# Optimization experiments

Measured on AMD Instinct MI355X. Metric: run time of the kernel, lower is better.

## Reference

```python
import math
import jax
import jax.numpy as jnp
from jax import lax
import numpy as np

D_MODEL = 1024
BATCH = 4
SEQ = 4096
DEPTH = 4

GRID_W = 64
CTX_LEN = 256
F32 = jnp.float32
EPS = 1e-6
NEG = -1e30
N_MOD = 9
FFN_RESIDUAL = 0.5
D_FF = 256 * math.ceil(8 * D_MODEL / 3 / 256)
HEAD_DIM = 64
A_Q_HEADS = D_MODEL // (2 * HEAD_DIM)
A_KV_HEADS = max(1, A_Q_HEADS // 4)
WINDOW = 128
BLOCK = 128
ROPE_BASE = 10000.0
R_DIM = 64
R_HEADS = D_MODEL // (2 * R_DIM)
R_CHUNK = 128
R_MIN_EXP = 5.0
A_Q_W = A_Q_HEADS * HEAD_DIM
A_KV_W = A_KV_HEADS * HEAD_DIM
R_W = R_HEADS * R_DIM
Q_WIDTHS = (A_Q_W, R_W, R_W)
KV_WIDTHS = (A_KV_W, A_KV_W, R_W, R_W)
Q_SIDE = sum(Q_WIDTHS)
IN_W = Q_SIDE + sum(KV_WIDTHS)
MIX_W = A_Q_W + R_W
HY_EMB = 33
HY_ORDER = 64
HY_SHORT = 3
HY_MAX_DECAY = math.log(1e-2) / 0.3
HY_MIN_DECAY = math.log(1e-2) / 1.5
N_EVEN = (DEPTH + 1) // 2
N_ODD = DEPTH // 2


def rmsnorm(x, g):
    xf = x.astype(F32)
    y = xf * lax.rsqrt(jnp.mean(xf * xf, -1, keepdims=True) + EPS)
    return (y * g.astype(F32)).astype(x.dtype)


def adaln_in(x, g, m, i):
    return rmsnorm(x, g) * (1.0 + m[:, :, 3 * i + 1]) + m[:, :, 3 * i]


def adaln_out(x, y, g, m, i, w):
    return x + w * m[:, :, 3 * i + 2] * rmsnorm(y, g)


def swiglu(h, w_gate, w_up, w_down):
    return (jax.nn.silu(h @ w_gate) * (h @ w_up)) @ w_down


def macaron_half(s, m, i, g_pre, g_post, w_gate, w_up, w_down):
    h = adaln_in(s, g_pre, m, i)
    return adaln_out(s, swiglu(h, w_gate, w_up, w_down), g_post, m, i, FFN_RESIDUAL)


def split_cols(z, widths):
    idx = np.cumsum(widths)[:-1].tolist()
    return jnp.split(z, idx, axis=-1)


def heads(a, d):
    return a.reshape(a.shape[0], a.shape[1], -1, d)


def axial_rope(L):
    n_rows = L // GRID_W
    row = jnp.repeat(jnp.arange(n_rows, dtype=F32), GRID_W)
    col = jnp.tile(jnp.arange(GRID_W, dtype=F32), n_rows)
    nf = HEAD_DIM // 4
    inv = ROPE_BASE ** (-jnp.arange(nf, dtype=F32) / nf)
    ang = jnp.concatenate([row[:, None] * inv, col[:, None] * inv], -1)
    return jnp.cos(ang), jnp.sin(ang)


def line_rope(L, d):
    inv = ROPE_BASE ** (-jnp.linspace(0.0, 1.0, d // 2, dtype=F32))
    ang = jnp.arange(L, dtype=F32)[:, None] * inv
    return jnp.cos(ang), jnp.sin(ang)


def apply_rope(x, cos, sin):
    half = x.shape[-1] // 2
    x1, x2 = x[..., :half], x[..., half:]
    c, s = cos[None, :, None], sin[None, :, None]
    return jnp.concatenate([x1 * c - x2 * s, x1 * s + x2 * c], -1).astype(x.dtype)


def window_attention(q, k, v, kc, vc, sink):
    Bn, L, Hq, dh = q.shape
    G = k.shape[2]
    R = Hq // G
    nb = L // BLOCK
    T = BLOCK
    qb = q.reshape(Bn, nb, T, G, R, dh)
    pad = ((0, 0), (T, T), (0, 0), (0, 0))
    kp = jnp.pad(k, pad).reshape(Bn, nb + 2, T, G, dh)
    vp = jnp.pad(v, pad).reshape(Bn, nb + 2, T, G, dh)
    kb = jnp.concatenate([kp[:, :-2], kp[:, 1:-1], kp[:, 2:]], axis=2)
    vb = jnp.concatenate([vp[:, :-2], vp[:, 1:-1], vp[:, 2:]], axis=2)
    qi = jnp.arange(T)[:, None]
    kj = jnp.arange(3 * T)[None, :]
    kpos = jnp.arange(nb)[:, None, None] * T - T + kj
    valid = (jnp.abs(kj - T - qi) <= WINDOW)[None] & (kpos >= 0) & (kpos < L)
    scale = HEAD_DIM ** -0.5
    s_loc = jnp.einsum('bnqgrd,bnkgd->bngrqk', qb, kb).astype(F32) * scale
    s_loc = jnp.where(valid[None, :, None, None], s_loc, NEG)
    s_ctx = jnp.einsum('bnqgrd,bcgd->bngrqc', qb, kc).astype(F32) * scale
    s_sink = jnp.broadcast_to(sink.astype(F32).reshape(G, R)[None, None, :, :, None, None],
                              s_loc.shape[:-1] + (1,))
    p = jax.nn.softmax(jnp.concatenate([s_loc, s_ctx, s_sink], -1), axis=-1).astype(v.dtype)
    o = (jnp.einsum('bngrqk,bnkgd->bnqgrd', p[..., :3 * T], vb)
         + jnp.einsum('bngrqc,bcgd->bnqgrd', p[..., 3 * T:-1], vc))
    return o.reshape(Bn, L, Hq * dh)


def context_attention(qc, kc, vc, sink):
    Bn, C, Hq, dh = qc.shape
    G = kc.shape[2]
    R = Hq // G
    qg = qc.reshape(Bn, C, G, R, dh)
    s = jnp.einsum('bqgrd,bkgd->bgrqk', qg, kc).astype(F32) * HEAD_DIM ** -0.5
    s_sink = jnp.broadcast_to(sink.astype(F32).reshape(G, R)[None, :, :, None, None], s.shape[:-1] + (1,))
    p = jax.nn.softmax(jnp.concatenate([s, s_sink], -1), axis=-1)[..., :-1].astype(vc.dtype)
    return jnp.einsum('bgrqk,bkgd->bqgrd', p, vc).reshape(Bn, C, Hq * dh)


def retention_chunks(q, k, v, log_g, s0):
    Bn, L, H, _ = q.shape
    dv = v.shape[-1]
    n = L // R_CHUNK
    T = R_CHUNK
    idx = jnp.arange(T, dtype=F32)
    diff = idx[:, None] - idx[None, :]
    d_in = jnp.where(diff[None] >= 0, jnp.exp(jnp.maximum(diff, 0.0)[None] * log_g[:, None, None]), 0.0)
    d_q = jnp.exp((idx + 1.0)[None, :] * log_g[:, None])
    d_k = jnp.exp((T - 1.0 - idx)[None, :] * log_g[:, None])
    d_c = jnp.exp(T * log_g)

    def to_chunks(a):
        return a.astype(F32).reshape(Bn, n, T, H, -1).transpose(1, 0, 3, 2, 4)

    def step(S, inp):
        qi, ki, vi = inp
        att = jnp.einsum('bhtd,bhsd->bhts', qi, ki) * d_in
        o = (jnp.einsum('bhts,bhse->bhte', att, vi)
             + jnp.einsum('bhtd,bhde->bhte', qi, S) * d_q[None, :, :, None])
        S = S * d_c[None, :, None, None] + jnp.einsum('bhsd,bhse->bhde', ki * d_k[None, :, :, None], vi)
        return S, o

    S, o = lax.scan(step, s0, (to_chunks(q), to_chunks(k), to_chunks(v)))
    return o.transpose(1, 0, 3, 2, 4).reshape(Bn, L, H, dv), S


def retention_final_state(k, v, log_g):
    L = k.shape[1]
    w = jnp.exp((L - 1.0 - jnp.arange(L, dtype=F32))[:, None] * log_g[None, :])
    return jnp.einsum('bthd,bthe,th->bhde', k.astype(F32), v.astype(F32), w)


def retention_out(o, g):
    o = o * lax.rsqrt(jnp.mean(o * o, -1, keepdims=True) + EPS)
    return o.reshape(o.shape[0], o.shape[1], -1).astype(g.dtype) * jax.nn.silu(g)


def even_mixer(h, hc, w_in, sink, decay_logit, w_out, rope_a, rope_r, ctx_full):
    lg_f = jax.nn.log_sigmoid(decay_logit[0].astype(F32))
    lg_b = jax.nn.log_sigmoid(decay_logit[1].astype(F32))
    z = h @ w_in
    aq, rq, rg = split_cols(z[..., :Q_SIDE], Q_WIDTHS)
    ak, av, rk, rv = split_cols(z[..., Q_SIDE:], KV_WIDTHS)
    aq = apply_rope(heads(aq, HEAD_DIM), *rope_a)
    ak = apply_rope(heads(ak, HEAD_DIM), *rope_a)
    av = heads(av, HEAD_DIM)
    rq = apply_rope(heads(rq, R_DIM), *rope_r)
    rk = apply_rope(heads(rk, R_DIM), *rope_r) * R_DIM ** -0.5
    rv = heads(rv, R_DIM)
    if ctx_full:
        zc = hc @ w_in
        aqc, rqc, rgc = split_cols(zc[..., :Q_SIDE], Q_WIDTHS)
        akc, avc, rkc, rvc = split_cols(zc[..., Q_SIDE:], KV_WIDTHS)
    else:
        akc, avc, rkc, rvc = split_cols(hc @ w_in[:, Q_SIDE:], KV_WIDTHS)
    akc, avc = heads(akc, HEAD_DIM), heads(avc, HEAD_DIM)
    rkc, rvc = heads(rkc, R_DIM) * R_DIM ** -0.5, heads(rvc, R_DIM)
    if ctx_full:
        aqc, rqc = heads(aqc, HEAD_DIM), heads(rqc, R_DIM)
        zero = jnp.zeros((hc.shape[0], R_HEADS, R_DIM, R_DIM), F32)
        oc_f, s_f = retention_chunks(rqc, rkc, rvc, lg_f, zero)
        oc_b, s_b = retention_chunks(rqc[:, ::-1], rkc[:, ::-1], rvc[:, ::-1], lg_b, zero)
        yc = jnp.concatenate([context_attention(aqc, akc, avc, sink),
                              retention_out(oc_f + oc_b[:, ::-1], rgc)], -1) @ w_out
    else:
        s_f = retention_final_state(rkc, rvc, lg_f)
        s_b = retention_final_state(rkc[:, ::-1], rvc[:, ::-1], lg_b)
        yc = None
    o_f, _ = retention_chunks(rq, rk, rv, lg_f, s_f)
    o_b, _ = retention_chunks(rq[:, ::-1], rk[:, ::-1], rv[:, ::-1], lg_b, s_b)
    a = window_attention(aq, ak, av, akc, avc, sink)
    y = jnp.concatenate([a, retention_out(o_f + o_b[:, ::-1], rg)], -1) @ w_out
    return y, yc


def hyena_filter(L, f0, fb0, f1, fb1, f2, fb2, f3, freq):
    t = jnp.linspace(0.0, 1.0, L, dtype=F32)[:, None]
    bands = (HY_EMB - 1) // 2
    w = 2.0 * math.pi * jnp.arange(L, dtype=F32)[:, None] / L
    f = jnp.linspace(1e-4, bands - 1, bands, dtype=F32)[None]
    z = jnp.concatenate([t, jnp.cos(f * w), -jnp.sin(f * w)], -1)
    fr = freq.astype(F32)
    a = jnp.sin(fr * (z @ f0.astype(F32) + fb0.astype(F32)))
    a = jnp.sin(fr * (a @ f1.astype(F32) + fb1.astype(F32)))
    a = jnp.sin(fr * (a @ f2.astype(F32) + fb2.astype(F32)))
    k = (a @ f3.astype(F32)).reshape(L, 2, D_MODEL)
    deltas = jnp.abs(jnp.linspace(HY_MIN_DECAY, HY_MAX_DECAY, D_MODEL, dtype=F32))
    k = k * jnp.exp(-t * deltas)[:, None, :]
    return k[:, 0], k[:, 1]


def bidir_fftconv(u, k_f, k_b, bias):
    L = u.shape[1]
    k = jnp.concatenate([k_f, jnp.zeros_like(k_f[:1]), k_b[:0:-1]], 0)
    uf = jnp.fft.rfft(u.astype(F32), n=2 * L, axis=1)
    kf = jnp.fft.rfft(k, n=2 * L, axis=0)
    y = jnp.fft.irfft(uf * kf[None], n=2 * L, axis=1)[:, :L]
    return (y + u.astype(F32) * bias.astype(F32)).astype(u.dtype)


def short_conv(z, w, b):
    L = z.shape[1]
    half = HY_SHORT // 2
    zp = jnp.pad(z, ((0, 0), (half, half), (0, 0)))
    return sum(zp[:, i:i + L] * w[i] for i in range(HY_SHORT)) + b


def hyena_mixer(h, w_in, b_in, w_sh, b_sh, f0, fb0, f1, fb1, f2, fb2, f3, freq, bias, w_out):
    L = h.shape[1]
    z = short_conv(h @ w_in + b_in, w_sh, b_sh)
    x0, x1, v = jnp.split(z, 3, axis=-1)
    k_f, k_b = hyena_filter(L, f0, fb0, f1, fb1, f2, fb2, f3, freq)
    y = x0 * bidir_fftconv(v * x1, k_f, k_b, bias)
    return y @ w_out


def setup_inputs(seed: int = 0) -> dict:
    key = jax.random.key(seed)
    ks = iter(jax.random.split(key, 32))
    D = D_MODEL

    def nrm(shape, s):
        return jax.random.normal(next(ks), shape, F32) * s

    expo = jnp.arange(R_HEADS, dtype=F32) + R_MIN_EXP
    decay0 = jnp.log(2.0 ** expo - 1.0)
# ... rest of the reference not shown
```

## Files before the change

### kernel.hip

```cpp
#include <hip/hip_runtime.h>
#include <hip/hip_cooperative_groups.h>
#include <cstdio>
namespace cg = cooperative_groups;

#define LAS __attribute__((address_space(3)))
typedef unsigned short bf16_t;
typedef short bf16x8 __attribute__((ext_vector_type(8)));
typedef short bf16x4 __attribute__((ext_vector_type(4)));
typedef float f32x4 __attribute__((ext_vector_type(4)));
typedef unsigned u32x4 __attribute__((ext_vector_type(4)));

constexpr int D = 1024, NB = 4, SEQ = 4096, CL = 256, TL = NB * SEQ, TC = NB * CL, T = TL + TC, DFF = 2816, INW = 2816, HYW = 3072;
constexpr int NMOD = 9;
constexpr float EPS = 1e-6f;
constexpr int NCH = 34;
constexpr int LDS_BYTES = 144 * 1024;

constexpr size_t SZ_WGU = (size_t)2 * DFF * D * 2, SZ_WD = (size_t)D * DFF * 2, SZ_WIN = (size_t)INW * D * 2, SZ_WOUT = (size_t)D * D * 2, SZ_HWIN = (size_t)HYW * D * 2;
constexpr size_t WS_WGU = 0;
constexpr size_t WS_WD = WS_WGU + 8 * SZ_WGU;
constexpr size_t WS_WIN = WS_WD + 8 * SZ_WD;
constexpr size_t WS_WOUT = WS_WIN + 2 * SZ_WIN;
constexpr size_t WS_HWIN = WS_WOUT + 2 * SZ_WOUT;
constexpr size_t WS_HWOUT = WS_HWIN + 2 * SZ_HWIN;
constexpr size_t WS_MOD = WS_HWOUT + 2 * SZ_WOUT;
constexpr size_t WS_ROPE = WS_MOD + (size_t)4 * 5 * NMOD * D * 4;
constexpr size_t WS_XC = WS_ROPE + (size_t)4 * SEQ * 32 * 4;
constexpr size_t WS_H = WS_XC + (size_t)TC * D * 4;
constexpr size_t WS_BIG = WS_H + (size_t)T * D * 2;
constexpr size_t WS_Y = WS_BIG + (size_t)T * HYW * 2;
constexpr size_t WS_MIX = WS_Y + (size_t)T * D * 4;
constexpr size_t SZ_ST = (size_t)NB * NCH * 8 * 4096 * 4;
constexpr size_t WS_ST = WS_MIX + (size_t)T * D * 2;
constexpr size_t SZ_KF = (size_t)(SEQ + CL) * 2 * D * 4;
constexpr size_t WS_KF = WS_ST + 4 * SZ_ST;
constexpr size_t WS_YP = WS_KF + 2 * SZ_KF;
constexpr size_t WS_BAR = WS_YP + (size_t)4 * TC * D * 4;
constexpr size_t WS_END = WS_BAR + 16384;

struct KP { const float* in[29]; float* out; unsigned char* ws; };
extern __shared__ __attribute__((aligned(16))) unsigned char g_smem[];
constexpr int PTAB_OFF = LDS_BYTES - 512;
__device__ __forceinline__ const float* pin_ld(int k) {
    const unsigned long long v = *(volatile LAS unsigned long long*)((LAS unsigned char*)g_smem + PTAB_OFF + 8 * k);
    const unsigned lo = __builtin_amdgcn_readfirstlane((unsigned)v), hi = __builtin_amdgcn_readfirstlane((unsigned)(v >> 32));
    return (const float*)(((unsigned long long)hi << 32) | lo);
}
struct KQ { float* out; unsigned char* ws; };
__device__ __forceinline__ KQ lq(KQ q) { asm volatile("" : "+s"(q.out), "+s"(q.ws)); return q; }

__device__ __forceinline__ bf16_t f2bf(float f) { unsigned u = __float_as_uint(f); u += 0x7FFFu + ((u >> 16) & 1u); return (bf16_t)(u >> 16); }
__device__ __forceinline__ float bf2f(bf16_t b) { return __uint_as_float(((unsigned)b) << 16); }
__device__ __forceinline__ float silu_f(float x) { return x * __builtin_amdgcn_rcpf(1.0f + __expf(-x)); }
__device__ __forceinline__ int ltid() { int t = threadIdx.x; asm volatile("" : "+v"(t)); return t; }
__device__ __forceinline__ float wave_sum(float v) {
#pragma unroll
    for (int o = 32; o > 0; o >>= 1) v += __shfl_xor(v, o, 64);
    return v;
}


#define XB_TMO      128
#define XB_XCNT(j)  (256  + 64 * (j))
#define XB_XSUB(j)  (1280 + 64 * (j))
#define XB_XGEN(j)  (2304 + 64 * (j))
#define XB_TOP      3328
#define XB_TOPGEN   3392
#define XCD_BAR_WORDS 3456
#define XB_SPIN_CAP (1u << 18)
__device__ __forceinline__ unsigned xb_ld(unsigned* p)              { return __hip_atomic_load(p, __ATOMIC_RELAXED, __HIP_MEMORY_SCOPE_AGENT); }
__device__ __forceinline__ unsigned xb_add(unsigned* p, unsigned v) { return __hip_atomic_fetch_add(p, v, __ATOMIC_RELAXED, __HIP_MEMORY_SCOPE_AGENT); }
// ... 39 lines not shown
            __builtin_amdgcn_fence(__ATOMIC_ACQUIRE, "agent");
            xb_add(&bar[XB_XGEN(x)], 1u);
            asm volatile("s_waitcnt vmcnt(0)" ::: "memory");
        } else {
            XB_SPIN(xb_ld(&bar[XB_XGEN(x)]) == gen, bar);
            __builtin_amdgcn_fence(__ATOMIC_ACQUIRE, "agent");
            asm volatile("s_waitcnt vmcnt(0)" ::: "memory");
        }
    }
    __syncthreads();
}
#define GRID_BAR() xcd_barrier_impl((unsigned*)(p.ws + WS_BAR), (volatile LAS unsigned*)((LAS unsigned char*)smem + LDS_BYTES - 16))

namespace pg8 {
constexpr int BM = 256, BK = 64, HALF = 128, HTB = HALF * BK * 2, STAGE_BYTES = 8 * HTB, NXCD = 8, WGM = 8;
__host__ __device__ __forceinline__ int lds_byte(int r, int c) { const int st = (r >> 4) * 2 + (c >> 5), rr = r & 15, cc = c & 31, ob = rr * 64 + cc * 2; return st * 1024 + (ob ^ (((ob >> 9) & 1) << 5)); }
__host__ __device__ __forceinline__ void stage_rc(int b, int& R, int& C) { const int st = b / 1024, sb = b % 1024, swz = sb ^ (((sb >> 9) & 1) << 5); R = (st >> 1) * 16 + swz / 64; C = (st & 1) * 32 + (swz % 64) / 2; }
__host__ __device__ __forceinline__ int perm32(int rho) { const int n = rho >> 4, i = rho & 15; return 8 * (i >> 2) + 4 * n + (i & 3); }
struct Unit { int pm, pn; };
struct Gemm { const bf16_t* A; const bf16_t* Bt; int M, N, K, ld; };
struct StaticOrder {
    int nM, nN, nwg, G, c;
    __device__ void init(int M, int N, int G_, int c_) { nM = M / BM; nN = N / BM; nwg = nM * nN; G = G_; c = c_; }
    __device__ bool next(int i, Unit& u) const {
        const long Lx = (long)i * G + c; if (Lx >= nwg) return false;
        int wgid = (int)Lx; { const int q = nwg / NXCD, r = nwg % NXCD, xcd = wgid % NXCD, off = wgid / NXCD; wgid = (xcd < r ? xcd * (q + 1) : r * (q + 1) + (xcd - r) * q) + off; }
        const int nig = WGM * nN, gid = wgid / nig, fm = gid * WGM, gsz = (nM - fm) < WGM ? (nM - fm) : WGM;
        u.pm = fm + ((wgid % nig) % gsz); u.pn = (wgid % nig) / gsz; return true;
    }
};
__device__ __forceinline__ unsigned cvt_pk_bf16(float lo, float hi) { unsigned r; asm volatile("v_cvt_pk_bf16_f32 %0, %1, %2" : "=v"(r) : "v"(lo), "v"(hi)); return r; }

struct EpiF32 {
    static constexpr bool PERM = false;
    float* C; int ldc;
    __device__ __forceinline__ void operator()(const f32x4 (&acc)[2][2][4][2], const Unit& u, int wr, int wc, int fr, int fq) const {
        const int row0 = u.pm * BM + wr * 64 + fr, col0 = u.pn * BM + wc * 32 + 4 * fq;
#pragma unroll
        for (int ai = 0; ai < 2; ++ai)
#pragma unroll
            for (int m = 0; m < 4; ++m) { float* rowp = C + (size_t)(row0 + ai * HALF + m * 16) * ldc + col0;
#pragma unroll
                for (int bj = 0; bj < 2; ++bj)
#pragma unroll
                    for (int n = 0; n < 2; ++n) *(f32x4*)(rowp + bj * HALF + n * 16) = acc[ai][bj][m][n]; }
    }
};
struct EpiBf16 {
    static constexpr bool PERM = true;
    bf16_t* O; int ldc; const float* bias;
    __device__ __forceinline__ void operator()(const f32x4 (&acc)[2][2][4][2], const Unit& u, int wr, int wc, int fr, int fq) const {
        const int row0 = u.pm * BM + wr * 64 + fr; const int col0 = u.pn * BM + wc * 32 + 8 * fq;
        f32x4 bv[2][2];
#pragma unroll
        for (int bj = 0; bj < 2; ++bj)
#pragma unroll
            for (int n = 0; n < 2; ++n) bv[bj][n] = bias ? *(const f32x4*)(bias + col0 + bj * HALF + 4 * n) : (f32x4){0.f, 0.f, 0.f, 0.f};
#pragma unroll
        for (int ai = 0; ai < 2; ++ai)
#pragma unroll
            for (int m = 0; m < 4; ++m) { bf16_t* rowp = O + (size_t)(row0 + ai * HALF + m * 16) * ldc + col0;
#pragma unroll
                for (int bj = 0; bj < 2; ++bj) { f32x4 v0 = acc[ai][bj][m][0] + bv[bj][0], v1 = acc[ai][bj][m][1] + bv[bj][1];
                    u32x4 w; w.x = cvt_pk_bf16(v0[0], v0[1]); w.y = cvt_pk_bf16(v0[2], v0[3]); w.z = cvt_pk_bf16(v1[0], v1[1]); w.w = cvt_pk_bf16(v1[2], v1[3]);
                    *(u32x4*)(rowp + bj * HALF) = w; } }
    }
};
struct EpiSwiGLU {
    static constexpr bool PERM = true;
    bf16_t* O; int ldc;
    __device__ __forceinline__ void operator()(const f32x4 (&acc)[2][2][4][2], const Unit& u, int wr, int wc, int fr, int fq) const {
        const int row0 = u.pm * BM + wr * 64 + fr; const int col0 = u.pn * HALF + wc * 32 + 8 * fq;
#pragma unroll
        for (int ai = 0; ai < 2; ++ai)
#pragma unroll
            for (int m = 0; m < 4; ++m) { bf16_t* rowp = O + (size_t)(row0 + ai * HALF + m * 16) * ldc + col0;
                float v[8];
#pragma unroll
                for (int n = 0; n < 2; ++n)
#pragma unroll
                    for (int j = 0; j < 4; ++j) { const float g = acc[ai][0][m][n][j], up = acc[ai][1][m][n][j]; v[n * 4 + j] = silu_f(g) * up; }
                u32x4 w; w.x = cvt_pk_bf16(v[0], v[1]); w.y = cvt_pk_bf16(v[2], v[3]); w.z = cvt_pk_bf16(v[4], v[5]); w.w = cvt_pk_bf16(v[6], v[7]);
                *(u32x4*)rowp = w; }
    }
};

template <class Epi, class Sched>
__device__ __forceinline__ void gemm_phase(LAS unsigned char* lds, const Gemm g, const Sched& S, const Epi& E) {
    const int tid = ltid(), wid = __builtin_amdgcn_readfirstlane(tid >> 6), lane = tid & 63, wr = wid >> 2, wc = wid & 3, fr = lane & 15, fq = lane >> 4;
    const int K = g.ld, nt = g.K / BK;
    unsigned voffA[2], voffB[2];
#pragma unroll
    for (int i = 0; i < 2; ++i) { int R, C; stage_rc(tid * 16 + i * 8192, R, C); const int Rb = Epi::PERM ? ((R & ~31) + perm32(R & 31)) : R;
        voffA[i] = (unsigned)(R * K + C) * 2u; voffB[i] = (unsigned)(Rb * K + C) * 2u; }
    const size_t kstep = (size_t)(BK * 2);
    const size_t hstep = (size_t)HALF * K * 2;
    const size_t tstep = 2 * hstep;
    const unsigned ldsw = (unsigned)wid * 1024u;
    const int aoff = lds_byte(wr * 64 + fr, fq * 8), boff = lds_byte(wc * 32 + fr, fq * 8);
#define PG8_SA(b, h) (((b) * 2 + (h)) * HTB)
#define PG8_SB(b, h) ((4 + (b) * 2 + (h)) * HTB)
#define PG8_STAGE(bufoff, gbase, voff) do { _Pragma("unroll") for (int _i = 0; _i < 2; ++_i) \
        __builtin_amdgcn_global_load_lds((const unsigned*)((const char*)(gbase) + (voff)[_i]), (LAS unsigned*)(lds + (bufoff) + ldsw + _i * 8192), 16, 0, 0); } while (0)
#define PG8_LDA(dst, b, h) do { _Pragma("unroll") for (int m = 0; m < 4; ++m) _Pragma("unroll") for (int k = 0; k < 2; ++k) dst[m][k] = *(const LAS bf16x8*)(lds + PG8_SA(b, h) + aoff + m * 2048 + k * 1024); } while (0)
#define PG8_LDB(dst, b, h) do { _Pragma("unroll") for (int n = 0; n < 2; ++n) _Pragma("unroll") for (int k = 0; k < 2; ++k) dst[n][k] = *(const LAS bf16x8*)(lds + PG8_SB(b, h) + boff + n * 2048 + k * 1024); } while (0)
#define PG8_MMA(ai, bj, At, Bt) do { __builtin_amdgcn_s_setprio(1); _Pragma("unroll") for (int m = 0; m < 4; ++m) _Pragma("unroll") for (int n = 0; n < 2; ++n) _Pragma("unroll") for (int k = 0; k < 2; ++k) \
        acc[ai][bj][m][n] = __builtin_amdgcn_mfma_f32_16x16x32_bf16(Bt[n][k], At[m][k], acc[ai][bj][m][n], 0, 0, 0); __builtin_amdgcn_s_setprio(0); } while (0)
#define PG8_WAIT_V(n) asm volatile("s_waitcnt vmcnt(" #n ")" ::: "memory")
#define PG8_WAIT_L(n) asm volatile("s_waitcnt lgkmcnt(" #n ")" ::: "memory")
#define PG8_BAR __builtin_amdgcn_s_barrier()
#define PG8_SCHED __builtin_amdgcn_sched_barrier(0)
    Unit cur, nxt; int ui = 0;
    if (!S.next(0, cur)) return;
    f32x4 acc[2][2][4][2];
#pragma unroll
    for (int a = 0; a < 2; ++a)
// ... 5 lines not shown
                for (int n = 0; n < 2; ++n) acc[a][b][m][n] = (f32x4){0.f, 0.f, 0.f, 0.f};
    bf16x8 At[4][2], B0[2][2], B1[2][2];
    const char* cA = (const char*)g.A + (size_t)cur.pm * tstep; const char* cB = (const char*)g.Bt + (size_t)cur.pn * tstep;
    PG8_STAGE(PG8_SB(0, 0), cB, voffB); PG8_STAGE(PG8_SA(0, 0), cA, voffA); PG8_STAGE(PG8_SB(0, 1), cB + hstep, voffB); PG8_STAGE(PG8_SA(0, 1), cA + hstep, voffA);
    if (wr == 1) PG8_BAR;
    PG8_WAIT_V(4); PG8_BAR;
    PG8_STAGE(PG8_SB(1, 0), cB + kstep, voffB); PG8_STAGE(PG8_SA(1, 0), cA + kstep, voffA); PG8_STAGE(PG8_SB(1, 1), cB + hstep + kstep, voffB);
    PG8_WAIT_V(6); PG8_BAR;
    for (;;) {
        const bool has_next = S.next(ui + 1, nxt);
        const char* nA = has_next ? (const char*)g.A + (size_t)nxt.pm * tstep : cA; const char* nB = has_next ? (const char*)g.Bt + (size_t)nxt.pn * tstep : cB;
        for (int t = 0; t < nt; t += 2) {
            const bool last = (t == nt - 2);
            const char* a1 = cA + (size_t)(t + 1) * kstep;
            const char* a2 = last ? nA : cA + (size_t)(t + 2) * kstep; const char* b2 = last ? nB : cB + (size_t)(t + 2) * kstep;
            const char* a3 = a2 + kstep; const char* b3 = b2 + kstep;
            PG8_LDB(B0, 0, 0); PG8_SCHED; PG8_LDA(At, 0, 0); PG8_STAGE(PG8_SA(1, 1), a1 + hstep, voffA);
            PG8_WAIT_L(8); PG8_BAR; PG8_WAIT_L(0); PG8_MMA(0, 0, At, B0); PG8_BAR; PG8_SCHED;
            PG8_LDB(B1, 0, 1); PG8_STAGE(PG8_SB(0, 0), b2, voffB);
            PG8_BAR; PG8_WAIT_L(0); PG8_MMA(0, 1, At, B1); PG8_BAR;
            PG8_LDA(At, 0, 1); PG8_STAGE(PG8_SA(0, 0), a2, voffA);
            PG8_BAR; PG8_WAIT_L(0); PG8_MMA(1, 0, At, B0); PG8_BAR; PG8_SCHED;
            PG8_STAGE(PG8_SB(0, 1), b2 + hstep, voffB);
            PG8_WAIT_V(6); PG8_BAR; PG8_MMA(1, 1, At, B1); PG8_BAR;
            PG8_LDB(B0, 1, 0); PG8_SCHED; PG8_LDA(At, 1, 0); PG8_STAGE(PG8_SA(0, 1), a2 + hstep, voffA);
            PG8_WAIT_L(8); PG8_BAR; PG8_WAIT_L(0); PG8_MMA(0, 0, At, B0); PG8_BAR; PG8_SCHED;
            PG8_LDB(B1, 1, 1); PG8_STAGE(PG8_SB(1, 0), b3, voffB);
            PG8_BAR; PG8_WAIT_L(0); PG8_MMA(0, 1, At, B1); PG8_BAR;
            PG8_LDA(At, 1, 1); PG8_STAGE(PG8_SA(1, 0), a3, voffA);
            PG8_BAR; PG8_WAIT_L(0); PG8_MMA(1, 0, At, B0); PG8_BAR; PG8_SCHED;
            PG8_STAGE(PG8_SB(1, 1), b3 + hstep, voffB);
            PG8_WAIT_V(6); PG8_BAR; PG8_MMA(1, 1, At, B1); PG8_BAR;
        }
        E(acc, cur, wr, wc, fr, fq);
        if (!has_next) break;
#pragma unroll
        for (int a = 0; a < 2; ++a)
#pragma unroll
            for (int b = 0; b < 2; ++b)
#pragma unroll
                for (int m = 0; m < 4; ++m)
#pragma unroll
                    for (int n = 0; n < 2; ++n) acc[a][b][m][n] = (f32x4){0.f, 0.f, 0.f, 0.f};
        cur = nxt; cA = nA; cB = nB; ++ui;
    }
    PG8_WAIT_V(0);
    if (wr == 0) PG8_BAR;
    PG8_BAR;
#undef PG8_SA
#undef PG8_SB
#undef PG8_STAGE
#undef PG8_LDA
#undef PG8_LDB
#undef PG8_MMA
#undef PG8_WAIT_V
#undef PG8_WAIT_L
#undef PG8_BAR
#undef PG8_SCHED
}
}

template <class Epi>
__device__ __forceinline__ void run_gemm(unsigned char* smem, const bf16_t* A, const bf16_t* Bt, int M, int N, int K, const Epi& E) {
    pg8::Gemm g{A, Bt, M, N, K, K}; pg8::StaticOrder S; S.init(M, N, (int)gridDim.x, (int)blockIdx.x);
    pg8::gemm_phase<Epi, pg8::StaticOrder>((LAS unsigned char*)smem, g, S, E);
}
__device__ __forceinline__ void run_gemm_f32_split(unsigned char* smem, const bf16_t* A, const bf16_t* Bt, int M, int K, bf16_t* Yo, float* YP) {
    { pg8::Gemm g{A, Bt, TL, D, K, K}; pg8::StaticOrder S; S.init(TL, D, (int)gridDim.x, (int)blockIdx.x); pg8::EpiBf16 E{Yo, D, nullptr};
      pg8::gemm_phase<pg8::EpiBf16, pg8::StaticOrder>((LAS unsigned char*)smem, g, S, E); }
    __syncthreads();
    if (M > TL && blockIdx.x < 64) {
        const int ks = blockIdx.x >> 4;
        int koff, klen;
        if (K == DFF) { koff = (ks < 2) ? ks * 768 : 1536 + (ks - 2) * 640; klen = (ks < 2) ? 768 : 640; }
        else { klen = K / 4; koff = ks * klen; }
        pg8::Gemm g{A + (size_t)TL * K + koff, Bt + koff, TC, D, klen, K}; pg8::StaticOrder S; S.init(TC, D, 16, (int)(blockIdx.x & 15)); pg8::EpiF32 E{YP + (size_t)ks * TC * D, D};
        pg8::gemm_phase<pg8::EpiF32, pg8::StaticOrder>((LAS unsigned char*)smem, g, S, E);
        __syncthreads();
    }
}

__device__ __forceinline__ float* xrow(const KQ p, int t) { return t < TL ? p.out + (size_t)t * D : (float*)(p.ws + WS_XC) + (size_t)(t - TL) * D; }
__device__ __forceinline__ int modrow(int t) { return t < TL ? (t >> 12) : 4; }
__device__ __forceinline__ const float* modp(const KQ p, int l, int mr, int idx) { return (const float*)(p.ws + WS_MOD) + ((size_t)(l * 5 + mr) * NMOD + idx) * D; }

__device__ __forceinline__ void p0_setup(const KQ p_in, float* sm) {
    const KQ p = lq(p_in);
    const int tid = ltid(), bid = blockIdx.x, nb = gridDim.x;
    const int gtid = bid * 512 + tid, gthreads = nb * 512;
    {
        float* rope = (float*)(p.ws + WS_ROPE);
        for (int idx = gtid; idx < SEQ * 32; idx += gthreads) {
            const int t = idx >> 5, i = idx & 31;
            const int ii = i & 15; const float pos = (i < 16) ? (float)(t >> 6) : (float)(t & 63);
            const float invA = powf(10000.0f, -(float)ii / 16.0f);
            const float angA = pos * invA;
            rope[idx] = cosf(angA); rope[SEQ * 32 + idx] = sinf(angA);
            const float ex = (float)i * (1.0f / 31.0f);
            const float invR = powf(10000.0f, -ex);
            const float angR = (float)t * invR;
            rope[2 * SEQ * 32 + idx] = cosf(angR); rope[3 * SEQ * 32 + idx] = sinf(angR);
        }
// ... 135 lines not shown
#pragma unroll
                        for (int q = 0; q < 4; ++q) wv[f][q] = f3[(fb + f) * 2048 + tid + 512 * q];
#pragma unroll
                    for (int f = 0; f < 4; ++f) {
                        const f32x4 av0 = *(const f32x4*)(a3 + (fb + f) * 16), av1 = *(const f32x4*)(a3 + (fb + f) * 16 + 4), av2 = *(const f32x4*)(a3 + (fb + f) * 16 + 8), av3 = *(const f32x4*)(a3 + (fb + f) * 16 + 12);
#pragma unroll
                        for (int q = 0; q < 4; ++q)
#pragma unroll
                            for (int e = 0; e < 4; ++e) { acc[q][e] += av0[e] * wv[f][q]; acc[q][4 + e] += av1[e] * wv[f][q]; acc[q][8 + e] += av2[e] * wv[f][q]; acc[q][12 + e] += av3[e] * wv[f][q]; }
                    }
                }
#pragma unroll
                for (int q = 0; q < 4; ++q) {
                    const int c = tid + 512 * q; const int dir = c >> 10, d = c & 1023;
                    const float delta = fabsf(HMIN + (float)d * ((HMAX - HMIN) / 1023.0f));
#pragma unroll
                    for (int ps = 0; ps < 16; ++ps) {
                        const float kvv = acc[q][ps] * expf(-tl[ps] * delta);
                        if (r < 256) {
                            bf16_t* rk = (bf16_t*)(p.ws + WS_KF + (size_t)o * SZ_KF) + (size_t)d * 8192;
                            const int m = p0 + ps;
                            if (dir == 0) rk[4095 - m] = f2bf(kvv); else if (m > 0) rk[4095 + m] = f2bf(kvv);
                            if (dir == 0 && m == 0) rk[8191] = 0;
                        } else kf[((size_t)dir * Lf + p0 + ps) * D + d] = kvv;
                    }
                }
            }
        }
        __syncthreads();
    }
}

__device__ __forceinline__ void rowphase(const KQ p_in, int Mupd, const bf16_t* Y, int lu, int gidx, float wgt, const float* gpost,
                         int Mnext, int ln, const float* gpre, int shidx, int scidx, bf16_t* Hout, bool from_input) {
    const KQ p = lq(p_in);
    const int tid = ltid(), w = tid >> 6, lane = tid & 63;
    const int Mmax = Mupd > Mnext ? Mupd : Mnext;
    for (int t = (blockIdx.x * 8 + w) * 2; t < Mmax; t += gridDim.x * 16) {
        float* xr = xrow(p, t); const int mr = modrow(t);
        const float* xs = xr;
        if (from_input) xs = (t < TL) ? pin_ld(0) + (size_t)t * D : pin_ld(2) + (size_t)(t - TL) * D;
        float4 xv[2][4];
#pragma unroll
        for (int rr = 0; rr < 2; ++rr)
#pragma unroll
            for (int q = 0; q < 4; ++q) xv[rr][q] = *(const float4*)(xs + rr * D + q * 256 + lane * 4);
        if (Y != nullptr && t < Mupd) {
            float4 yv[2][4]; float ss[2] = {0.f, 0.f};
#pragma unroll
            for (int rr = 0; rr < 2; ++rr)
#pragma unroll
                for (int q = 0; q < 4; ++q) {
                    if (t < TL) { const bf16x4 yb = *(const bf16x4*)(Y + (size_t)(t + rr) * D + q * 256 + lane * 4);
                        yv[rr][q] = make_float4(bf2f((bf16_t)yb[0]), bf2f((bf16_t)yb[1]), bf2f((bf16_t)yb[2]), bf2f((bf16_t)yb[3])); }
                    else { const float* yp = (const float*)(p.ws + WS_YP) + (size_t)(t + rr - TL) * D + q * 256 + lane * 4;
                        const float4 a0 = *(const float4*)yp, a1 = *(const float4*)(yp + (size_t)TC * D), a2 = *(const float4*)(yp + (size_t)2 * TC * D), a3 = *(const float4*)(yp + (size_t)3 * TC * D);
                        yv[rr][q] = make_float4(a0.x + a1.x + a2.x + a3.x, a0.y + a1.y + a2.y + a3.y, a0.z + a1.z + a2.z + a3.z, a0.w + a1.w + a2.w + a3.w); }
                    ss[rr] += yv[rr][q].x * yv[rr][q].x + yv[rr][q].y * yv[rr][q].y + yv[rr][q].z * yv[rr][q].z + yv[rr][q].w * yv[rr][q].w; }
            ss[0] = wave_sum(ss[0]); ss[1] = wave_sum(ss[1]);
            float wgl = wgt; asm volatile("" : "+v"(wgl));
            const float r0 = rsqrtf(ss[0] * (1.0f / D) + EPS) * wgl, r1 = rsqrtf(ss[1] * (1.0f / D) + EPS) * wgl;
            const float* gm = modp(p, lu, mr, gidx);
#pragma unroll
            for (int q = 0; q < 4; ++q) {
                const float4 g4 = *(const float4*)(gm + q * 256 + lane * 4); const float4 p4 = *(const float4*)(gpost + q * 256 + lane * 4);
                const float cx = g4.x * p4.x, cy = g4.y * p4.y, cz = g4.z * p4.z, cw = g4.w * p4.w;
                xv[0][q].x += r0 * cx * yv[0][q].x; xv[0][q].y += r0 * cy * yv[0][q].y; xv[0][q].z += r0 * cz * yv[0][q].z; xv[0][q].w += r0 * cw * yv[0][q].w;
                xv[1][q].x += r1 * cx * yv[1][q].x; xv[1][q].y += r1 * cy * yv[1][q].y; xv[1][q].z += r1 * cz * yv[1][q].z; xv[1][q].w += r1 * cw * yv[1][q].w;
                *(float4*)(xr + q * 256 + lane * 4) = xv[0][q]; *(float4*)(xr + D + q * 256 + lane * 4) = xv[1][q];
            }
        }
// ... 521 lines not shown
    for (int it = blockIdx.x; it < (TL / 64) * 16; it += gridDim.x) {
        const int c0 = (it & 15) * 64, t0 = (it >> 4) * 64;
        __syncthreads();
        { const int ch = tid >> 3, tk = (tid & 7) * 8; *(u32x4*)(tile + ch * 72 + tk) = *(const u32x4*)(HMT + (size_t)(c0 + ch) * TL + t0 + tk); }
        __syncthreads();
        { const int tok = tid >> 3, cg8 = (tid & 7) * 8; unsigned short v[8];
#pragma unroll
          for (int j = 0; j < 8; ++j) v[j] = tile[(cg8 + j) * 72 + tok];
          u32x4 o4; o4.x = v[0] | ((unsigned)v[1] << 16); o4.y = v[2] | ((unsigned)v[3] << 16); o4.z = v[4] | ((unsigned)v[5] << 16); o4.w = v[6] | ((unsigned)v[7] << 16);
          *(u32x4*)(MIX + (size_t)(t0 + tok) * D + c0 + cg8) = o4; }
    }
    __syncthreads();
}

__global__ void __launch_bounds__(512, 2) mega_fwd(KP kp) {
    unsigned char* const smem = g_smem;
    if (threadIdx.x < 29) *(LAS unsigned long long*)((LAS unsigned char*)g_smem + PTAB_OFF + 8 * threadIdx.x) = ((const unsigned long long*)__builtin_amdgcn_kernarg_segment_ptr())[threadIdx.x];
    KQ p; p.out = kp.out; p.ws = kp.ws;
    cg::grid_group grid = cg::this_grid();
    if (threadIdx.x < 4) ((volatile LAS unsigned*)(LAS unsigned char*)smem)[(LDS_BYTES - 16) / 4 + threadIdx.x] = 0u;
    __syncthreads();
    if (threadIdx.x == 0) (void)xb_add(&((unsigned*)(lq(p).ws + WS_BAR))[XB_XCNT(xb_xcc_id())], 1u);
    grid.sync();
    float* smf = (float*)smem;
#define Hb ((bf16_t*)(lq(p).ws + WS_H))
#define BIG ((bf16_t*)(lq(p).ws + WS_BIG))
#define Y ((bf16_t*)(lq(p).ws + WS_Y))
#define MIX ((bf16_t*)(lq(p).ws + WS_MIX))

#ifndef NO_P0
    p0_setup(p, smf);
#endif
    GRID_BAR();
    rowphase(p, 0, nullptr, 0, 0, 0.f, nullptr, T, 0, pin_ld(6), 0, 1, Hb, true);
    GRID_BAR();
    for (int l = 0; l < 4; ++l) {
        const bool ctx_live = l <= 2, ctx_full = l < 2;
        const int Mff = ctx_live ? T : TL, Mpost = ctx_full ? T : TL;
        for (int sub = 0; sub < 3; ++sub) {
            if (sub != 1) {
                const int fi = sub >> 1; const int M = (sub == 0) ? Mff : Mpost;
                { pg8::EpiSwiGLU E{BIG, DFF}; run_gemm(smem, Hb, (const bf16_t*)(lq(p).ws + WS_WGU + (size_t)(l * 2 + fi) * SZ_WGU), M, 2 * DFF, D, E); }
                GRID_BAR();
                run_gemm_f32_split(smem, BIG, (const bf16_t*)(lq(p).ws + WS_WD + (size_t)(l * 2 + fi) * SZ_WD), M, DFF, Y, (float*)(lq(p).ws + WS_YP));
                GRID_BAR();
                if (sub == 0) rowphase(p, M, Y, l, 2, 0.5f, pin_ld(7) + (size_t)(l * 3 + 0) * D, Mff, l, pin_ld(6) + (size_t)(l * 3 + 1) * D, 3, 4, Hb, l == 0);
                else {
                    const int ln = l + 1; const int Mn = (ln < 4) ? ((ln <= 2) ? T : TL) : 0;
                    rowphase(p, M, Y, l, 8, 0.5f, pin_ld(7) + (size_t)(l * 3 + 2) * D, Mn, ln < 4 ? ln : l, pin_ld(6) + (size_t)((ln < 4 ? ln : l) * 3 + 0) * D, 0, 1, ln < 4 ? Hb : nullptr, false);
                }
                GRID_BAR();
            } else {
                if ((l & 1) == 0) {
                    const int e = l >> 1;
                    { pg8::EpiBf16 E{BIG, INW, nullptr}; run_gemm(smem, Hb, (const bf16_t*)(lq(p).ws + WS_WIN + (size_t)e * SZ_WIN), Mff, INW, D, E); }
                    GRID_BAR();
#ifndef NO_M1
                    m1_rope_states(p, e, smf);
#endif
                    GRID_BAR();
#ifndef NO_M2
                    m2_scan(p, e);
#endif
                    GRID_BAR();
#ifndef NO_M3
                    m3_outputs(p, e, ctx_full, smem);
#endif
                    GRID_BAR();
                    run_gemm_f32_split(smem, MIX, (const bf16_t*)(lq(p).ws + WS_WOUT + (size_t)e * SZ_WOUT), Mpost, D, Y, (float*)(lq(p).ws + WS_YP));
                    GRID_BAR();
                } else {
                    const int o = l >> 1;
                    { pg8::EpiBf16 E{BIG, HYW, pin_ld(16) + (size_t)o * HYW}; run_gemm(smem, Hb, (const bf16_t*)(lq(p).ws + WS_HWIN + (size_t)o * SZ_HWIN), Mpost, HYW, D, E); }
                    GRID_BAR();
#ifndef NO_H2
                    h2_shortconv(p, o, Mpost, smem);
#endif
                    GRID_BAR();
#ifndef NO_H3
                    h3_longconv(p, o, ctx_full, smem);
#endif
                    GRID_BAR();
                    h3b_transpose(p, smem);
                    GRID_BAR();
                    run_gemm_f32_split(smem, MIX, (const bf16_t*)(lq(p).ws + WS_HWOUT + (size_t)o * SZ_WOUT), Mpost, D, Y, (float*)(lq(p).ws + WS_YP));
                    GRID_BAR();
                }
                rowphase(p, Mpost, Y, l, 5, 1.0f, pin_ld(7) + (size_t)(l * 3 + 1) * D, Mpost, l, pin_ld(6) + (size_t)(l * 3 + 2) * D, 6, 7, Hb, false);
                GRID_BAR();
            }
        }
    }
}

extern "C" void kernel_launch(void* const* d_in, const int* in_sizes, int n_in, void* d_out, int out_size, void* d_ws, size_t ws_size, hipStream_t stream) {
    static int grid = 0;
    if (grid == 0) {
        if (n_in != 29 || out_size != TL * D || ws_size < WS_END) { fprintf(stderr, "kernel_launch: unexpected shapes: n_in %d out %d ws %zu (need %zu)\n", n_in, out_size, ws_size, (size_t)WS_END); grid = -1; return; }
        int dev = 0, cus = 0, per_cu = 0;
        (void)hipGetDevice(&dev);
        (void)hipDeviceGetAttribute(&cus, hipDeviceAttributeMultiprocessorCount, dev);
        if (hipFuncSetAttribute((const void*)mega_fwd, hipFuncAttributeMaxDynamicSharedMemorySize, LDS_BYTES) != hipSuccess) { fprintf(stderr, "kernel_launch: hipFuncSetAttribute failed\n"); grid = -1; return; }
        if (hipOccupancyMaxActiveBlocksPerMultiprocessor(&per_cu, (const void*)mega_fwd, 512, LDS_BYTES) != hipSuccess || per_cu < 1) { fprintf(stderr, "kernel_launch: occupancy query says %d\n", per_cu); per_cu = 1; }
        (void)hipGetLastError();
        grid = cus;
    }
    if (grid < 0) return;
    (void)hipMemsetAsync((unsigned char*)d_ws + WS_BAR, 0, 16384, stream);
    KP kp{};
    for (int i = 0; i < 29; ++i) kp.in[i] = (const float*)d_in[i];
    kp.out = (float*)d_out; kp.ws = (unsigned char*)d_ws;
    void* args[] = {&kp};
    hipError_t e = hipLaunchCooperativeKernel((const void*)mega_fwd, dim3(grid), dim3(512), args, LDS_BYTES, stream);
    if (e != hipSuccess) fprintf(stderr, "cooperative launch failed: %s (grid %d)\n", hipGetErrorString(e), grid);
}
```

Baseline: 4.963 ms.

## Fuse residual adaLN-out and next RMSNorm into output-projection GEMM epilogue

Replaces the bf16 Y write, grid barrier and separate rowphase pass for latent rows with an epilogue in the down/output-projection GEMM. Each tile computes partial row sums of squares, exchanges them across the four column tiles through global slots and counters, then applies the residual gated update and the next sublayer's adaLN-in to write H directly. Context rows still go through rowphase. This removes a full read/write pass and one grid barrier per sublayer, but adds spin-waiting between tiles of the same row block, which depends on all four co-tiles being resident together (grid is capped at 256).

```diff
diff --git a/kernel.hip b/kernel.hip
--- a/kernel.hip
+++ b/kernel.hip
@@ -36,7 +36,10 @@
 constexpr size_t WS_KF = WS_ST + 4 * SZ_ST;
 constexpr size_t WS_YP = WS_KF + 2 * SZ_KF;
 constexpr size_t WS_BAR = WS_YP + (size_t)4 * TC * D * 4;
-constexpr size_t WS_END = WS_BAR + 16384;
+constexpr size_t WS_CNT = WS_BAR + 16384;
+constexpr size_t SZ_CNT = (size_t)12 * 2 * 64 * 256;
+constexpr size_t WS_SLOT = WS_CNT + SZ_CNT;
+constexpr size_t WS_END = WS_SLOT + (size_t)2 * TL * 4 * 4;
 
 struct KP { const float* in[29]; float* out; unsigned char* ws; };
 extern __shared__ __attribute__((aligned(16))) unsigned char g_smem[];
@@ -142,7 +145,7 @@
 __device__ __forceinline__ unsigned cvt_pk_bf16(float lo, float hi) { unsigned r; asm volatile("v_cvt_pk_bf16_f32 %0, %1, %2" : "=v"(r) : "v"(lo), "v"(hi)); return r; }
 
 struct EpiF32 {
-    static constexpr bool PERM = false;
+    static constexpr bool PERM = false, AFTER_DRAIN = false;
     float* C; int ldc;
     __device__ __forceinline__ void operator()(const f32x4 (&acc)[2][2][4][2], const Unit& u, int wr, int wc, int fr, int fq) const {
         const int row0 = u.pm * BM + wr * 64 + fr, col0 = u.pn * BM + wc * 32 + 4 * fq;
@@ -157,7 +160,7 @@
     }
 };
 struct EpiBf16 {
-    static constexpr bool PERM = true;
+    static constexpr bool PERM = true, AFTER_DRAIN = false;
     bf16_t* O; int ldc; const float* bias;
     __device__ __forceinline__ void operator()(const f32x4 (&acc)[2][2][4][2], const Unit& u, int wr, int wc, int fr, int fq) const {
         const int row0 = u.pm * BM + wr * 64 + fr; const int col0 = u.pn * BM + wc * 32 + 8 * fq;
@@ -177,7 +180,7 @@
     }
 };
 struct EpiSwiGLU {
-    static constexpr bool PERM = true;
+    static constexpr bool PERM = true, AFTER_DRAIN = false;
     bf16_t* O; int ldc;
     __device__ __forceinline__ void operator()(const f32x4 (&acc)[2][2][4][2], const Unit& u, int wr, int wc, int fr, int fq) const {
         const int row0 = u.pm * BM + wr * 64 + fr; const int col0 = u.pn * HALF + wc * 32 + 8 * fq;
@@ -192,6 +195,98 @@
                     for (int j = 0; j < 4; ++j) { const float g = acc[ai][0][m][n][j], up = acc[ai][1][m][n][j]; v[n * 4 + j] = silu_f(g) * up; }
                 u32x4 w; w.x = cvt_pk_bf16(v[0], v[1]); w.y = cvt_pk_bf16(v[2], v[3]); w.z = cvt_pk_bf16(v[4], v[5]); w.w = cvt_pk_bf16(v[6], v[7]);
                 *(u32x4*)rowp = w; }
+    }
+};
+
+
+__device__ __forceinline__ void row_exchange(const f32x4 (&v)[2][2][4][2], const Unit& u, int wr, int wc, int fr, int fq, LAS unsigned char* lds, int wid, int lane, float* slots, unsigned* cnt) {
+    LAS float* P = (LAS float*)lds;
+    LAS float* S = (LAS float*)(lds + 4096);
+#pragma unroll
+    for (int ai = 0; ai < 2; ++ai)
+#pragma unroll
+        for (int m = 0; m < 4; ++m) {
+            float sq = 0.f;
+#pragma unroll
+            for (int bj = 0; bj < 2; ++bj)
+#pragma unroll
+                for (int n = 0; n < 2; ++n) { const f32x4 x = v[ai][bj][m][n]; sq += (x[0] * x[0] + x[1] * x[1]) + (x[2] * x[2] + x[3] * x[3]); }
+            sq += __shfl_xor(sq, 16); sq += __shfl_xor(sq, 32);
+            if (fq == 0) P[(ai * HALF + wr * 64 + m * 16 + fr) * 4 + wc] = sq;
+        }
+    asm volatile("s_waitcnt lgkmcnt(0)" ::: "memory"); __builtin_amdgcn_s_barrier(); asm volatile("" ::: "memory");
+    const int row = wid * 32 + (lane & 31);
+    if (lane < 32) {
+        const float tot = (P[row * 4 + 0] + P[row * 4 + 1]) + (P[row * 4 + 2] + P[row * 4 + 3]);
+        __hip_atomic_store((unsigned*)slots + ((size_t)(u.pm * BM + row) * 4 + u.pn), __float_as_uint(tot), __ATOMIC_RELAXED, __HIP_MEMORY_SCOPE_AGENT);
+    }
+    asm volatile("s_waitcnt vmcnt(0)" ::: "memory");
+    if (lane == 0) __hip_atomic_fetch_add(cnt + 64 * u.pm, 1u, __ATOMIC_RELAXED, __HIP_MEMORY_SCOPE_AGENT);
+    if (wid == 0) {
+        for (unsigned sp = 0; sp < (1u << 21); ++sp) {
+            if ((unsigned)__builtin_amdgcn_readfirstlane(__hip_atomic_load(cnt + 64 * u.pm, __ATOMIC_RELAXED, __HIP_MEMORY_SCOPE_AGENT)) >= 32u) break;
+            __builtin_amdgcn_s_sleep(2);
+        }
+        __builtin_amdgcn_fence(__ATOMIC_ACQUIRE, "agent");
+    }
+    asm volatile("s_waitcnt vmcnt(0) lgkmcnt(0)" ::: "memory"); __builtin_amdgcn_s_barrier(); asm volatile("" ::: "memory");
+    if (lane < 32) {
+        const unsigned* sl = (const unsigned*)slots + (size_t)(u.pm * BM + row) * 4;
+        float tot = 0.f;
+#pragma unroll
+        for (int t = 0; t < 4; ++t) tot += __uint_as_float(__hip_atomic_load(sl + t, __ATOMIC_RELAXED, __HIP_MEMORY_SCOPE_AGENT));
+        S[row] = tot;
+    }
+    asm volatile("s_waitcnt vmcnt(0) lgkmcnt(0)" ::: "memory"); __builtin_amdgcn_s_barrier(); asm volatile("" ::: "memory");
+}
+struct EpiFusedRow {
+    static constexpr bool PERM = false, AFTER_DRAIN = true;
+    const float* xin; float* xout; bf16_t* H;
+    const float* gate; const float* gpost; float wgt;
+    const float* gpre; const float* shift; const float* scale;
+    float* slots; unsigned* cnt;
+    __device__ __forceinline__ void operator()(const f32x4 (&)[2][2][4][2], const Unit&, int, int, int, int) const {}
+    __device__ __forceinline__ void fused(f32x4 (&acc)[2][2][4][2], const Unit& u, int wr, int wc, int fr, int fq, LAS unsigned char* lds, int wid, int lane) const {
+        const LAS float* S = (const LAS float*)(lds + 4096);
+        const int col0 = u.pn * BM + wc * 32 + 4 * fq; const size_t mb = (size_t)(u.pm >> 4) * (NMOD * D);
+        row_exchange(acc, u, wr, wc, fr, fq, lds, wid, lane, slots, cnt);
+        {
+            f32x4 cw[2][2];
+#pragma unroll
+            for (int bj = 0; bj < 2; ++bj)
+#pragma unroll
+                for (int n = 0; n < 2; ++n) cw[bj][n] = *(const f32x4*)(gate + mb + col0 + bj * HALF + n * 16) * *(const f32x4*)(gpost + col0 + bj * HALF + n * 16);
+#pragma unroll
+            for (int ai = 0; ai < 2; ++ai)
+#pragma unroll
+                for (int m = 0; m < 4; ++m) { const int r = ai * HALF + wr * 64 + m * 16 + fr; const float r1 = rsqrtf(S[r] * (1.0f / D) + EPS) * wgt; const size_t off = (size_t)(u.pm * BM + r) * D + col0;
+#pragma unroll
+                    for (int bj = 0; bj < 2; ++bj)
+#pragma unroll
+                        for (int n = 0; n < 2; ++n) { const f32x4 xv = *(const f32x4*)(xin + off + bj * HALF + n * 16); const f32x4 xn = xv + (cw[bj][n] * r1) * acc[ai][bj][m][n];
+                            acc[ai][bj][m][n] = xn; *(f32x4*)(xout + off + bj * HALF + n * 16) = xn; }
+                    asm volatile("" : "+v"(acc[ai][0][m][0]), "+v"(acc[ai][0][m][1]), "+v"(acc[ai][1][m][0]), "+v"(acc[ai][1][m][1]));
+                    asm volatile("" ::: "memory"); }
+        }
+        if (H == nullptr) return;
+        row_exchange(acc, u, wr, wc, fr, fq, lds, wid, lane, slots + (size_t)TL * 4, cnt + 64 * 64);
+        {
+            f32x4 gm[2][2], sh[2][2];
+#pragma unroll
+            for (int bj = 0; bj < 2; ++bj)
+#pragma unroll
+                for (int n = 0; n < 2; ++n) { const int c = col0 + bj * HALF + n * 16; gm[bj][n] = *(const f32x4*)(gpre + c) * (*(const f32x4*)(scale + mb + c) + 1.0f); sh[bj][n] = *(const f32x4*)(shift + mb + c); }
+#pragma unroll
+            for (int ai = 0; ai < 2; ++ai)
+#pragma unroll
+                for (int m = 0; m < 4; ++m) { const int r = ai * HALF + wr * 64 + m * 16 + fr; const float r2 = rsqrtf(S[r] * (1.0f / D) + EPS); const size_t off = (size_t)(u.pm * BM + r) * D + col0;
+#pragma unroll
+                    for (int bj = 0; bj < 2; ++bj)
+#pragma unroll
+                        for (int n = 0; n < 2; ++n) { const f32x4 hv = (acc[ai][bj][m][n] * r2) * gm[bj][n] + sh[bj][n];
+                            uint2 w2; w2.x = cvt_pk_bf16(hv[0], hv[1]); w2.y = cvt_pk_bf16(hv[2], hv[3]); *(uint2*)(H + off + bj * HALF + n * 16) = w2; }
+                    asm volatile("" ::: "memory"); }
+        }
     }
 };
 
@@ -263,7 +358,7 @@
             PG8_STAGE(PG8_SB(1, 1), b3 + hstep, voffB);
             PG8_WAIT_V(6); PG8_BAR; PG8_MMA(1, 1, At, B1); PG8_BAR;
         }
-        E(acc, cur, wr, wc, fr, fq);
+        if constexpr (!Epi::AFTER_DRAIN) E(acc, cur, wr, wc, fr, fq);
         if (!has_next) break;
 #pragma unroll
         for (int a = 0; a < 2; ++a)
@@ -278,6 +373,7 @@
     PG8_WAIT_V(0);
     if (wr == 0) PG8_BAR;
     PG8_BAR;
+    if constexpr (Epi::AFTER_DRAIN) E.fused(acc, cur, wr, wc, fr, fq, lds, wid, lane);
 #undef PG8_SA
 #undef PG8_SB
 #undef PG8_STAGE
@@ -296,9 +392,9 @@
     pg8::Gemm g{A, Bt, M, N, K, K}; pg8::StaticOrder S; S.init(M, N, (int)gridDim.x, (int)blockIdx.x);
     pg8::gemm_phase<Epi, pg8::StaticOrder>((LAS unsigned char*)smem, g, S, E);
 }
-__device__ __forceinline__ void run_gemm_f32_split(unsigned char* smem, const bf16_t* A, const bf16_t* Bt, int M, int K, bf16_t* Yo, float* YP) {
-    { pg8::Gemm g{A, Bt, TL, D, K, K}; pg8::StaticOrder S; S.init(TL, D, (int)gridDim.x, (int)blockIdx.x); pg8::EpiBf16 E{Yo, D, nullptr};
-      pg8::gemm_phase<pg8::EpiBf16, pg8::StaticOrder>((LAS unsigned char*)smem, g, S, E); }
+__device__ __forceinline__ void run_gemm_f32_split(unsigned char* smem, const bf16_t* A, const bf16_t* Bt, int M, int K, const pg8::EpiFusedRow& EF, float* YP) {
+    { pg8::Gemm g{A, Bt, TL, D, K, K}; pg8::StaticOrder S; S.init(TL, D, (int)gridDim.x, (int)blockIdx.x);
+      pg8::gemm_phase<pg8::EpiFusedRow, pg8::StaticOrder>((LAS unsigned char*)smem, g, S, EF); }
     __syncthreads();
     if (M > TL && blockIdx.x < 64) {
         const int ks = blockIdx.x >> 4;
@@ -500,11 +596,11 @@
 }
 
 __device__ __forceinline__ void rowphase(const KQ p_in, int Mupd, const bf16_t* Y, int lu, int gidx, float wgt, const float* gpost,
-                         int Mnext, int ln, const float* gpre, int shidx, int scidx, bf16_t* Hout, bool from_input) {
+                         int Mnext, int ln, const float* gpre, int shidx, int scidx, bf16_t* Hout, bool from_input, int tbeg) {
     const KQ p = lq(p_in);
     const int tid = ltid(), w = tid >> 6, lane = tid & 63;
     const int Mmax = Mupd > Mnext ? Mupd : Mnext;
-    for (int t = (blockIdx.x * 8 + w) * 2; t < Mmax; t += gridDim.x * 16) {
+    for (int t = tbeg + (blockIdx.x * 8 + w) * 2; t < Mmax; t += gridDim.x * 16) {
         float* xr = xrow(p, t); const int mr = modrow(t);
         const float* xs = xr;
         if (from_input) xs = (t < TL) ? pin_ld(0) + (size_t)t * D : pin_ld(2) + (size_t)(t - TL) * D;
@@ -1092,24 +1188,18 @@
     p0_setup(p, smf);
 #endif
     GRID_BAR();
-    rowphase(p, 0, nullptr, 0, 0, 0.f, nullptr, T, 0, pin_ld(6), 0, 1, Hb, true);
+    rowphase(p, 0, nullptr, 0, 0, 0.f, nullptr, T, 0, pin_ld(6), 0, 1, Hb, true, 0);
     GRID_BAR();
     for (int l = 0; l < 4; ++l) {
         const bool ctx_live = l <= 2, ctx_full = l < 2;
         const int Mff = ctx_live ? T : TL, Mpost = ctx_full ? T : TL;
         for (int sub = 0; sub < 3; ++sub) {
+            const bf16_t* Ao; const bf16_t* Bo; int Ko; int Mo;
             if (sub != 1) {
                 const int fi = sub >> 1; const int M = (sub == 0) ? Mff : Mpost;
                 { pg8::EpiSwiGLU E{BIG, DFF}; run_gemm(smem, Hb, (const bf16_t*)(lq(p).ws + WS_WGU + (size_t)(l * 2 + fi) * SZ_WGU), M, 2 * DFF, D, E); }
                 GRID_BAR();
-                run_gemm_f32_split(smem, BIG, (const bf16_t*)(lq(p).ws + WS_WD + (size_t)(l * 2 + fi) * SZ_WD), M, DFF, Y, (float*)(lq(p).ws + WS_YP));
-                GRID_BAR();
-                if (sub == 0) rowphase(p, M, Y, l, 2, 0.5f, pin_ld(7) + (size_t)(l * 3 + 0) * D, Mff, l, pin_ld(6) + (size_t)(l * 3 + 1) * D, 3, 4, Hb, l == 0);
-                else {
-                    const int ln = l + 1; const int Mn = (ln < 4) ? ((ln <= 2) ? T : TL) : 0;
-                    rowphase(p, M, Y, l, 8, 0.5f, pin_ld(7) + (size_t)(l * 3 + 2) * D, Mn, ln < 4 ? ln : l, pin_ld(6) + (size_t)((ln < 4 ? ln : l) * 3 + 0) * D, 0, 1, ln < 4 ? Hb : nullptr, false);
-                }
-                GRID_BAR();
+                Ao = BIG; Bo = (const bf16_t*)(lq(p).ws + WS_WD + (size_t)(l * 2 + fi) * SZ_WD); Ko = DFF; Mo = M;
             } else {
                 if ((l & 1) == 0) {
                     const int e = l >> 1;
@@ -1127,8 +1217,7 @@
                     m3_outputs(p, e, ctx_full, smem);
 #endif
                     GRID_BAR();
-                    run_gemm_f32_split(smem, MIX, (const bf16_t*)(lq(p).ws + WS_WOUT + (size_t)e * SZ_WOUT), Mpost, D, Y, (float*)(lq(p).ws + WS_YP));
-                    GRID_BAR();
+                    Bo = (const bf16_t*)(lq(p).ws + WS_WOUT + (size_t)e * SZ_WOUT);
                 } else {
                     const int o = l >> 1;
                     { pg8::EpiBf16 E{BIG, HYW, pin_ld(16) + (size_t)o * HYW}; run_gemm(smem, Hb, (const bf16_t*)(lq(p).ws + WS_HWIN + (size_t)o * SZ_HWIN), Mpost, HYW, D, E); }
@@ -1143,10 +1232,27 @@
                     GRID_BAR();
                     h3b_transpose(p, smem);
                     GRID_BAR();
-                    run_gemm_f32_split(smem, MIX, (const bf16_t*)(lq(p).ws + WS_HWOUT + (size_t)o * SZ_WOUT), Mpost, D, Y, (float*)(lq(p).ws + WS_YP));
-                    GRID_BAR();
+                    Bo = (const bf16_t*)(lq(p).ws + WS_HWOUT + (size_t)o * SZ_WOUT);
                 }
-                rowphase(p, Mpost, Y, l, 5, 1.0f, pin_ld(7) + (size_t)(l * 3 + 1) * D, Mpost, l, pin_ld(6) + (size_t)(l * 3 + 2) * D, 6, 7, Hb, false);
+                Ao = MIX; Ko = D; Mo = Mpost;
+            }
+            const int gidx = 2 + 3 * sub;
+            const int ln = (sub == 2) ? l + 1 : l; const bool has_next = ln < 4; const int lnn = has_next ? ln : l;
+            const int pre_i = (sub == 2) ? 0 : sub + 1;
+            const int Mn = has_next ? ((sub == 2) ? ((ln <= 2) ? T : TL) : ((sub == 0) ? Mff : Mpost)) : 0;
+            const float* gpost = pin_ld(7) + (size_t)(l * 3 + sub) * D; const float* gpre = pin_ld(6) + (size_t)(lnn * 3 + pre_i) * D;
+            const float wg = (sub == 1) ? 1.0f : 0.5f;
+            {
+                pg8::EpiFusedRow EF;
+                EF.xin = (l == 0 && sub == 0) ? pin_ld(0) : (const float*)lq(p).out; EF.xout = lq(p).out; EF.H = has_next ? Hb : nullptr;
+                EF.gate = modp(lq(p), l, 0, gidx); EF.gpost = gpost; EF.wgt = wg;
+                EF.gpre = gpre; EF.shift = modp(lq(p), lnn, 0, 3 * pre_i); EF.scale = modp(lq(p), lnn, 0, 3 * pre_i + 1);
+                EF.slots = (float*)(lq(p).ws + WS_SLOT); EF.cnt = (unsigned*)(lq(p).ws + WS_CNT) + (size_t)(l * 3 + sub) * 2 * 64 * 64;
+                run_gemm_f32_split(smem, Ao, Bo, Mo, Ko, EF, (float*)(lq(p).ws + WS_YP));
+            }
+            GRID_BAR();
+            if (Mo > TL) {
+                rowphase(p, Mo, Y, l, gidx, wg, gpost, Mn, lnn, gpre, 3 * pre_i, 3 * pre_i + 1, has_next ? Hb : nullptr, l == 0 && sub == 0, TL);
                 GRID_BAR();
             }
         }
@@ -1163,10 +1269,10 @@
         if (hipFuncSetAttribute((const void*)mega_fwd, hipFuncAttributeMaxDynamicSharedMemorySize, LDS_BYTES) != hipSuccess) { fprintf(stderr, "kernel_launch: hipFuncSetAttribute failed\n"); grid = -1; return; }
         if (hipOccupancyMaxActiveBlocksPerMultiprocessor(&per_cu, (const void*)mega_fwd, 512, LDS_BYTES) != hipSuccess || per_cu < 1) { fprintf(stderr, "kernel_launch: occupancy query says %d\n", per_cu); per_cu = 1; }
         (void)hipGetLastError();
-        grid = cus;
+        grid = cus >= 256 ? 256 : cus;
     }
     if (grid < 0) return;
-    (void)hipMemsetAsync((unsigned char*)d_ws + WS_BAR, 0, 16384, stream);
+    (void)hipMemsetAsync((unsigned char*)d_ws + WS_BAR, 0, 16384 + SZ_CNT, stream);
     KP kp{};
     for (int i = 0; i < 29; ++i) kp.in[i] = (const float*)d_in[i];
     kp.out = (float*)d_out; kp.ws = (unsigned char*)d_ws;
```

Result: faster. 4.797 ms (-3.4%).
